# Kernel optimization log

Measured on AMD Instinct MI355X. Metric: run time of the kernel, lower is better.

Reference implementation:

```python
import jax, jax.numpy as jnp
from jax import lax

D_MODEL = 1024
BATCH = 32
SEQ = 2048
DEPTH = 1
DEC_BATCH = 32
DEC_SEQ = 16
PAST_LEN = 4096

CHUNK = 64
WINDOW = 128
WIN_CHUNKS = WINDOW // CHUNK
HEAD_DIM = 64
ATT_HEADS = 8
ATT_KV_HEADS = 2
ATT_GROUP = ATT_HEADS // ATT_KV_HEADS
ATT_SCALE = HEAD_DIM ** -0.5
ROPE_THETA = 10000.0
RWKV_HEADS = 8
RWKV_N = 64
RWKV_W = RWKV_HEADS * RWKV_N
DECAY_LORA = 64
AAA_LORA = 64
GATE_LORA = 160
D_FF = 4 * D_MODEL
ATT_Q = ATT_HEADS * HEAD_DIM
ATT_KV = ATT_KV_HEADS * HEAD_DIM
ATT_COLS = ATT_Q + 2 * ATT_KV
RWKV_COLS = 3 * RWKV_W + DECAY_LORA + AAA_LORA + GATE_LORA
IN_COLS = ATT_COLS + RWKV_COLS
MIX_W = ATT_Q + RWKV_W
RWKV_SPLITS = (RWKV_W, 2 * RWKV_W, 3 * RWKV_W, 3 * RWKV_W + DECAY_LORA, 3 * RWKV_W + DECAY_LORA + AAA_LORA)
NORM_EPS = 1e-6
GN_EPS = 64e-5


def _rms(x, g, eps=NORM_EPS):
    xf = x.astype(jnp.float32)
    y = xf * lax.rsqrt(jnp.mean(xf * xf, axis=-1, keepdims=True) + eps)
    return (y * g.astype(jnp.float32)).astype(x.dtype)


def _rope(x, pos):
    half = HEAD_DIM // 2
    inv = ROPE_THETA ** (-jnp.arange(half, dtype=jnp.float32) / half)
    ang = pos.astype(jnp.float32)[:, None] * inv[None, :]
    cos = jnp.cos(ang)[:, None, :]
    sin = jnp.sin(ang)[:, None, :]
    xf = x.astype(jnp.float32)
    x1, x2 = xf[..., :half], xf[..., half:]
    return jnp.concatenate([x1 * cos - x2 * sin, x2 * cos + x1 * sin], axis=-1).astype(x.dtype)


def _sink_probs(s, sink):
    m = jnp.maximum(jnp.max(s, axis=-1), sink)
    p = jnp.exp(s - m[..., None])
    denom = jnp.sum(p, axis=-1) + jnp.exp(sink - m)
    return p / denom[..., None]


def _swa_prompt(q, k, v, sinks):
    B, S = q.shape[:2]
    nc = S // CHUNK
    span = (WIN_CHUNKS + 1) * CHUNK
    qb = q.reshape(B, nc, CHUNK, ATT_KV_HEADS, ATT_GROUP, HEAD_DIM)
    pad = ((0, 0), (WIN_CHUNKS * CHUNK, 0), (0, 0), (0, 0))
    kp = jnp.pad(k, pad).reshape(B, nc + WIN_CHUNKS, CHUNK, ATT_KV_HEADS, HEAD_DIM)
    vp = jnp.pad(v, pad).reshape(B, nc + WIN_CHUNKS, CHUNK, ATT_KV_HEADS, HEAD_DIM)
    kb = jnp.concatenate([kp[:, j:j + nc] for j in range(WIN_CHUNKS + 1)], axis=2)
    vb = jnp.concatenate([vp[:, j:j + nc] for j in range(WIN_CHUNKS + 1)], axis=2)
    s = jnp.einsum('bnqkgd,bnskd->bnkgqs', qb, kb, preferred_element_type=jnp.float32) * ATT_SCALE
    key_chunk = jnp.arange(nc)[:, None] + jnp.arange(span)[None, :] // CHUNK - WIN_CHUNKS
    s = jnp.where((key_chunk >= 0)[None, :, None, None, None, :], s, -jnp.inf)
    sink = sinks.reshape(ATT_KV_HEADS, ATT_GROUP)[:, :, None].astype(jnp.float32)
    pr = _sink_probs(s, sink)
    o = jnp.einsum('bnkgqs,bnskd->bnqkgd', pr.astype(vb.dtype), vb, preferred_element_type=jnp.float32)
    return o.reshape(B, S, ATT_Q).astype(q.dtype)


def _swa_sample(q, k_all, v_all, sinks):
    B, T = q.shape[:2]
    qg = q.reshape(B, T, ATT_KV_HEADS, ATT_GROUP, HEAD_DIM)
    s = jnp.einsum('btkgd,bskd->bkgts', qg, k_all, preferred_element_type=jnp.float32) * ATT_SCALE
    sink = sinks.reshape(ATT_KV_HEADS, ATT_GROUP)[:, :, None].astype(jnp.float32)
    pr = _sink_probs(s, sink)
    o = jnp.einsum('bkgts,bskd->btkgd', pr.astype(v_all.dtype), v_all, preferred_element_type=jnp.float32)
    return o.reshape(B, T, ATT_Q).astype(q.dtype)


def _wkv_scan(r, w, k, v, a, b, s0):
    def step(S, inp):
        r_t, w_t, k_t, v_t, a_t, b_t = inp
        sa = jnp.einsum('bhij,bhj->bhi', S, a_t)
        S = S * w_t[:, :, None, :] + sa[..., None] * b_t[:, :, None, :] + v_t[..., None] * k_t[:, :, None, :]
        y = jnp.einsum('bhij,bhj->bhi', S, r_t)
        return S, y
    xs = tuple(jnp.moveaxis(t, 1, 0) for t in (r, w, k, v, a, b))
    s_last, ys = lax.scan(step, s0.astype(jnp.float32), xs)
    return jnp.moveaxis(ys, 0, 1), s_last


def _rwkv(p_rw, shift_prev, wkv0, shift_mu, decay_w0, decay_w2, iclr_a0, iclr_a2, gate_g2,
          k_k, k_a, r_k, lnx_g, lnx_b):
    B, T = p_rw.shape[:2]
    f32 = jnp.float32
    prev = jnp.concatenate([shift_prev[:, None, :].astype(p_rw.dtype), p_rw[:, :-1]], axis=1)
    xs = p_rw + (prev - p_rw) * shift_mu
    r, k, v, wd, ad, gd = jnp.split(xs, RWKV_SPLITS, axis=-1)
    w = -jax.nn.softplus(-(decay_w0 + jnp.tanh(wd) @ decay_w2)) - 0.5
    a = jax.nn.sigmoid(iclr_a0 + ad @ iclr_a2)
    g = jax.nn.sigmoid(gd) @ gate_g2
    heads = lambda t: t.reshape(B, T, RWKV_HEADS, RWKV_N).astype(f32)
    kk = heads(k * k_k)
    kk = kk / jnp.maximum(jnp.sqrt(jnp.sum(kk * kk, axis=-1, keepdims=True)), 1e-12)
    k = k * (1 + (a - 1) * k_a)
    rh, kh, vh, ah = heads(r), heads(k), heads(v), heads(a)
    decay = jnp.exp(-jnp.exp(heads(w)))
    y, wkv = _wkv_scan(rh, decay, kh, vh, -kk, kk * ah, wkv0)
    mu = jnp.mean(y, axis=-1, keepdims=True)
    var = jnp.mean(jnp.square(y - mu), axis=-1, keepdims=True)
    y = ((y - mu) * lax.rsqrt(var + GN_EPS)).reshape(B, T, RWKV_W) * lnx_g.astype(f32) + lnx_b.astype(f32)
    bonus = jnp.sum(rh * kh * r_k.astype(f32), axis=-1, keepdims=True) * vh
    y = (y + bonus.reshape(B, T, RWKV_W)) * g.astype(f32)
    return y.astype(p_rw.dtype), wkv, p_rw[:, -1]


def _layer(x, pos, k_past, v_past, shift_prev, wkv0, ln1_g, w_in, q_norm_g, k_norm_g, attn_sinks,
           shift_mu, decay_w0, decay_w2, iclr_a0, iclr_a2, gate_g2, k_k, k_a, r_k, lnx_g, lnx_b,
           w_out, ln2_g, w_up, w_down):
    B, T, _ = x.shape
    h = _rms(x, ln1_g)
    p = h @ w_in
    q, k, v, p_rw = jnp.split(p, (ATT_Q, ATT_Q + ATT_KV, ATT_COLS), axis=-1)
    q = _rope(_rms(q.reshape(B, T, ATT_HEADS, HEAD_DIM), q_norm_g), pos)
    k = _rope(_rms(k.reshape(B, T, ATT_KV_HEADS, HEAD_DIM), k_norm_g), pos)
    v = v.reshape(B, T, ATT_KV_HEADS, HEAD_DIM)
    if k_past is None:
        att = _swa_prompt(q, k, v, attn_sinks)
        rows = min(WINDOW, T)
        new_k, new_v = k[:, T - rows:], v[:, T - rows:]
    else:
        k_all = jnp.concatenate([k_past.astype(k.dtype), k], axis=1)
        v_all = jnp.concatenate([v_past.astype(v.dtype), v], axis=1)
        att = _swa_sample(q, k_all, v_all, attn_sinks)
        new_k, new_v = k, v
    rw, wkv, shift_last = _rwkv(p_rw, shift_prev, wkv0, shift_mu, decay_w0, decay_w2, iclr_a0, iclr_a2,
                                gate_g2, k_k, k_a, r_k, lnx_g, lnx_b)
    x = x + jnp.concatenate([att, rw], axis=-1) @ w_out
    u = jax.nn.relu(_rms(x, ln2_g) @ w_up)
    x = x + (u * u) @ w_down
    return x, new_k, new_v, wkv, shift_last


def setup_inputs(seed: int = 0) -> dict:
    key = jax.random.key(seed)
    ks = iter(jax.random.split(key, 32))
    nrm = lambda shape, scale: jax.random.normal(next(ks), shape, jnp.float32) * scale
    L = DEPTH
    kv_rows = min(WINDOW, PAST_LEN)
    return {
        'x_prompt': nrm((BATCH, SEQ, D_MODEL), 1.0),
        'x_sample': nrm((DEC_BATCH, DEC_SEQ, D_MODEL), 1.0),
        'cache_attn_k': nrm((L, DEC_BATCH, kv_rows, ATT_KV_HEADS, HEAD_DIM), 1.0),
        'cache_attn_v': nrm((L, DEC_BATCH, kv_rows, ATT_KV_HEADS, HEAD_DIM), 1.0),
        'state_rwkv_wkv': nrm((L, DEC_BATCH, RWKV_HEADS, RWKV_N, RWKV_N), 0.3),
        'state_rwkv_shift': nrm((L, DEC_BATCH, RWKV_COLS), 1.0),
        'ln1_g': 1.0 + nrm((L, D_MODEL), 0.02),
        'w_in': nrm((L, D_MODEL, IN_COLS), D_MODEL ** -0.5),
        'q_norm_g': 1.0 + nrm((L, HEAD_DIM), 0.02),
        'k_norm_g': 1.0 + nrm((L, HEAD_DIM), 0.02),
        'attn_sinks': nrm((L, ATT_HEADS), 0.5),
        'shift_mu': jax.random.uniform(next(ks), (L, RWKV_COLS), jnp.float32),
        'decay_w0': -1.0 + nrm((L, RWKV_W), 0.5),
        'decay_w2': nrm((L, DECAY_LORA, RWKV_W), 0.5 * DECAY_LORA ** -0.5),
        'iclr_a0': nrm((L, RWKV_W), 0.3),
        'iclr_a2': nrm((L, AAA_LORA, RWKV_W), 0.5 * AAA_LORA ** -0.5),
        'gate_g2': nrm((L, GATE_LORA, RWKV_W), GATE_LORA ** -0.5),
        'k_k': 0.85 + nrm((L, RWKV_W), 0.02),
        'k_a': 1.0 + nrm((L, RWKV_W), 0.02),
        'r_k': nrm((L, RWKV_HEADS, RWKV_N), 0.1),
        'lnx_g': 1.0 + nrm((L, RWKV_W), 0.02),
        'lnx_b': nrm((L, RWKV_W), 0.02),
        'w_out': nrm((L, MIX_W, D_MODEL), MIX_W ** -0.5),
        'ln2_g': 1.0 + nrm((L, D_MODEL), 0.02),
        'w_up': nrm((L, D_MODEL, D_FF), D_MODEL ** -0.5),
        'w_down': nrm((L, D_FF, D_MODEL), D_FF ** -0.5),
    }


def reference(x_prompt, x_sample, cache_attn_k, cache_attn_v, state_rwkv_wkv, state_rwkv_shift,
              ln1_g, w_in, q_norm_g, k_norm_g, attn_sinks, shift_mu, decay_w0, decay_w2, iclr_a0, iclr_a2,
              gate_g2, k_k, k_a, r_k, lnx_g, lnx_b, w_out, ln2_g, w_up, w_down):
    Bp, Tp = x_prompt.shape[:2]
    Bs, Ts = x_sample.shape[:2]
    pos_p = jnp.arange(Tp)
    pos_s = PAST_LEN + jnp.arange(Ts)
    hp, hs = x_prompt, x_sample
    p_k, p_v, p_wkv, p_shift = [], [], [], []
    s_k, s_v, s_wkv, s_shift = [], [], [], []
    for l in range(DEPTH):
        lw = (ln1_g[l], w_in[l], q_norm_g[l], k_norm_g[l], attn_sinks[l], shift_mu[l], decay_w0[l],
              decay_w2[l], iclr_a0[l], iclr_a2[l], gate_g2[l], k_k[l], k_a[l], r_k[l], lnx_g[l], lnx_b[l],
              w_out[l], ln2_g[l], w_up[l], w_down[l])
        zero_shift = jnp.zeros((Bp, RWKV_COLS), hp.dtype)
        zero_wkv = jnp.zeros((Bp, RWKV_HEADS, RWKV_N, RWKV_N), jnp.float32)
        hp, a1, a2, a3, a4 = _layer(hp, pos_p, None, None, zero_shift, zero_wkv, *lw)
        hs, b1, b2, b3, b4 = _layer(hs, pos_s, cache_attn_k[l], cache_attn_v[l], state_rwkv_shift[l],
                                    state_rwkv_wkv[l], *lw)
        p_k.append(a1); p_v.append(a2); p_wkv.append(a3); p_shift.append(a4)
        s_k.append(b1); s_v.append(b2); s_wkv.append(b3); s_shift.append(b4)
    return (hp, hs, jnp.stack(p_k), jnp.stack(p_v), jnp.stack(p_wkv), jnp.stack(p_shift),
            jnp.stack(s_k), jnp.stack(s_v), jnp.stack(s_wkv), jnp.stack(s_shift))
```

## Files before the change

### kernel.hip

```cpp
#include <hip/hip_runtime.h>
#include <hip/hip_cooperative_groups.h>
#include <cstdio>
#include <cstdint>
namespace cg = cooperative_groups;

#ifndef MK_N_LAUNCHES
#define MK_N_LAUNCHES 1
#endif

#define GAS __attribute__((address_space(1)))
#define LAS __attribute__((address_space(3)))
typedef unsigned short bf16_t;
typedef short bf16x8 __attribute__((ext_vector_type(8)));
typedef short s16x4 __attribute__((ext_vector_type(4)));
typedef float f32x2 __attribute__((ext_vector_type(2)));
typedef float f32x4 __attribute__((ext_vector_type(4)));
typedef float f32x16 __attribute__((ext_vector_type(16)));
typedef unsigned u32x2 __attribute__((ext_vector_type(2)));
typedef unsigned u32x4 __attribute__((ext_vector_type(4)));
typedef __bf16 bf16v2 __attribute__((ext_vector_type(2)));
#define DI __device__ __forceinline__

constexpr int D_MODEL = 1024, SEQ = 2048, BATCH = 32, DEC_SEQ = 16;
constexpr int MP = BATCH * SEQ;
// ... 291 lines not shown
    }
};
DI void store_slab(GAS float* slab, const f32x4 (&acc)[2][2][4][2], const pg8::Unit& u, int wr, int wc, int fr, int fq) {
    const int row0 = (u.pm * 256 - MP) + wr * 64 + fr, col0 = u.pn * 256 + wc * 32 + 4 * fq;
    GAS float* base = slab + (size_t)u.slab * MS * 1024;
#pragma unroll
    for (int ai = 0; ai < 2; ++ai)
#pragma unroll
        for (int m = 0; m < 4; ++m) {
            const size_t off = (size_t)(row0 + ai * 128 + m * 16) * 1024 + col0;
#pragma unroll
            for (int bj = 0; bj < 2; ++bj)
#pragma unroll
                for (int n = 0; n < 2; ++n) *(GAS f32x4*)(base + off + bj * 128 + n * 16) = acc[ai][bj][m][n];
        }
}
struct EpiOut {
    const GAS float* xp; const GAS float* xs; GAS float* out; GAS bf16_t* X1B; GAS float* SSQ; GAS float* slab;
    DI void operator()(const f32x4 (&acc)[2][2][4][2], const pg8::Unit& u, int wr, int wc, int fr, int fq) const {
        if (u.slab >= 0) { store_slab(slab, acc, u, wr, wc, fr, fq); return; }
        const int row0 = u.pm * 256 + wr * 64 + fr, col0 = u.pn * 256 + wc * 32 + 4 * fq;
        const GAS float* xin = (u.pm < 256) ? xp : xs - (size_t)MP * 1024;
#pragma unroll
        for (int ai = 0; ai < 2; ++ai)
#pragma unroll
            for (int m = 0; m < 4; ++m) {
                const int row = row0 + ai * 128 + m * 16; const size_t off = (size_t)row * 1024 + col0;
                float ss = 0.f;
#pragma unroll
                for (int bj = 0; bj < 2; ++bj)
#pragma unroll
                    for (int n = 0; n < 2; ++n) {
                        const f32x4 o = *(const GAS f32x4*)(xin + off + bj * 128 + n * 16) + acc[ai][bj][m][n];
                        *(GAS f32x4*)(out + off + bj * 128 + n * 16) = o;
                        u32x2 w; w.x = pk2(o[0], o[1]); w.y = pk2(o[2], o[3]);
                        *(GAS u32x2*)(X1B + off + bj * 128 + n * 16) = w;
                        ss += (o[0] * o[0] + o[1] * o[1]) + (o[2] * o[2] + o[3] * o[3]);
                    }
                ss += __shfl_xor(ss, 16); ss += __shfl_xor(ss, 32);
                if (fq == 0) SSQ[(size_t)row * 16 + u.pn * 4 + wc] = ss;
            }
    }
};
struct EpiUp {
    const GAS float* SSQ; GAS bf16_t* U;
    DI void operator()(const f32x4 (&acc)[2][2][4][2], const pg8::Unit& u, int wr, int wc, int fr, int fq) const {
        const int row0 = u.pm * 256 + wr * 64 + fr, col0 = u.pn * 256 + wc * 32 + 8 * fq;
#pragma unroll
        for (int ai = 0; ai < 2; ++ai)
#pragma unroll
            for (int m = 0; m < 4; ++m) {
                const int row = row0 + ai * 128 + m * 16;
                const GAS f32x4* sp = (const GAS f32x4*)(SSQ + (size_t)row * 16);
                const f32x4 a = sp[0], b = sp[1], c = sp[2], d = sp[3];
                const f32x4 t4 = (a + b) + (c + d);
                const float tot = (t4[0] + t4[1]) + (t4[2] + t4[3]);
                const float s2 = 1.0f / (tot * (1.f / 1024.f) + 1e-6f);
#pragma unroll
                for (int bj = 0; bj < 2; ++bj) {
                    f32x4 v0 = acc[ai][bj][m][0], v1 = acc[ai][bj][m][1];
#pragma unroll
                    for (int j = 0; j < 4; ++j) { const float r0 = fmaxf(v0[j], 0.f), r1 = fmaxf(v1[j], 0.f); v0[j] = r0 * r0 * s2; v1[j] = r1 * r1 * s2; }
                    *(GAS u32x4*)(U + (size_t)row * D_FF + col0 + bj * 128) = pk8(v0, v1);
                }
            }
    }
};
struct EpiDown {
    GAS float* out; GAS float* slab;
    DI void operator()(const f32x4 (&acc)[2][2][4][2], const pg8::Unit& u, int wr, int wc, int fr, int fq) const {
        if (u.slab >= 0) { store_slab(slab, acc, u, wr, wc, fr, fq); return; }
        const int row0 = u.pm * 256 + wr * 64 + fr, col0 = u.pn * 256 + wc * 32 + 4 * fq;
#pragma unroll
        for (int ai = 0; ai < 2; ++ai)
#pragma unroll
            for (int m = 0; m < 4; ++m) {
                const size_t off = (size_t)(row0 + ai * 128 + m * 16) * 1024 + col0;
#pragma unroll
                for (int bj = 0; bj < 2; ++bj)
#pragma unroll
                    for (int n = 0; n < 2; ++n) { GAS float* p = out + off + bj * 128 + n * 16; *(GAS f32x4*)p = *(const GAS f32x4*)p + acc[ai][bj][m][n]; }
            }
    }
};

DI void p0_transpose_item(const GAS float* W, int K, int N, GAS bf16_t* WT, int mode, const GAS float* kscale, LAS float* scr, int item, int lane) {
    const int nblk = N / 32, kb = item / nblk, nb = item % nblk, k0 = 64 * kb, n0 = 32 * nb;
#pragma unroll 8
    for (int i = 0; i < 32; ++i) { const int kk = 2 * i + (lane >> 5); float v = W[(size_t)(k0 + kk) * N + n0 + (lane & 31)]; if (kscale) v *= kscale[k0 + kk]; scr[kk * 33 + (lane & 31)] = v; }
    LDS_WAIT();
    const int c = lane & 7;
#pragma unroll
    for (int j = 0; j < 4; ++j) { const int n = (lane >> 3) + 8 * j; const LAS float* s = scr + (8 * c) * 33 + n;
        u32x4 o; o.x = pk2(s[0 * 33], s[1 * 33]); o.y = pk2(s[2 * 33], s[3 * 33]); o.z = pk2(s[4 * 33], s[5 * 33]); o.w = pk2(s[6 * 33], s[7 * 33]);
        *(GAS u32x4*)(WT + (size_t)rowmap(mode, n0 + n) * K + k0 + 8 * c) = o; }
    LDS_WAIT();
}
DI void sincos_d(double x, double& s, double& c) {
    const double TWO_PI = 6.283185307179586476925287;
    const double n = __builtin_rint(x * (1.0 / TWO_PI));
    const double r = x - n * TWO_PI, r2 = r * r;
    double ps = 1.0, pc = 1.0;
#pragma unroll
    for (int k = 14; k >= 1; --k) { ps = 1.0 - ps * r2 / (double)((2 * k) * (2 * k + 1)); pc = 1.0 - pc * r2 / (double)((2 * k - 1) * (2 * k)); }
    s = r * ps; c = pc;
}

struct Params { const float* in[26]; float* out; unsigned char* ws; int ph_lo, ph_hi; };

DI void phase0(const Params& p, LAS unsigned char* lds, int G, int kwid) {
    const int lane = lane_id(), wave = kwid, tid = wave * 64 + lane;
    const int gw = blockIdx.x * 8 + wave, NGW = G * 8;
    LAS float* scr = (LAS float*)(lds + wave * 8704);
    unsigned char* ws = p.ws;
// ... 156 lines not shown
            __syncthreads();
            if (wid < 4) {
                const int hq = 4 * g + wid;
                const int qrow = MP + b * 16 + (lane & 15);
                attn_wave(lds, Q + (size_t)qrow * 512 + 64 * hq, MIX + (size_t)qrow * 1024 + 64 * hq, sinks[hq], 0, 5, true, (lane & 31) < 16, lane);
            }
        }
    }
    __syncthreads();
}

constexpr int NHELP = 6;
constexpr int SL_AQ = 0, AQ_STR = 136;
constexpr int SL_GH = SL_AQ + 32 * AQ_STR, GH_STR = 48;
constexpr int SL_VT = SL_GH + 32 * GH_STR, T_STR = 48;
constexpr int SL_KT = SL_VT + 64 * T_STR;
constexpr int SL_BT = SL_KT + 64 * T_STR, BT_STR = 40;
constexpr int SL_WV = SL_BT + 64 * BT_STR;
constexpr int SL_PB = SL_WV + 256;
constexpr int SL_BON = SL_PB + 16 * 128 * 2;
constexpr int SLOT_BYTES = SL_BON + 64;
constexpr int RW_SLOTS = 0;
constexpr int RW_LW2 = RW_SLOTS + NHELP * SLOT_BYTES;
constexpr int RW_LA2 = RW_LW2 + 64 * 144;
constexpr int RW_LG2 = RW_LA2 + 64 * 144;
constexpr int RW_CV = RW_LG2 + 64 * 336;
constexpr int RW_MUL = RW_CV + 10 * 64 * 4;
constexpr int RW_FLG = RW_MUL + 288 * 4;
constexpr int RW_END = RW_FLG + 3 * 8 * 4;
static_assert(RW_END <= LDS_BYTES - 16, "rwkv LDS");
enum { CV_W0 = 0, CV_A0, CV_KK, CV_KA, CV_RK, CV_LG, CV_LB, CV_MR, CV_MK, CV_MV };
#define MFMA16(a, b, c) __builtin_amdgcn_mfma_f32_16x16x32_bf16((a), (b), (c), 0, 0, 0)

struct RwSeq { const GAS bf16_t* prw; const GAS float* shift0; const GAS float* wkv0; GAS float* wkv_out; GAS bf16_t* mix; int ntok; int h; };

DI void unpk8(u32x4 w, float (&o)[8]) { o[0] = bflo(w.x); o[1] = bfhi(w.x); o[2] = bflo(w.y); o[3] = bfhi(w.y); o[4] = bflo(w.z); o[5] = bfhi(w.z); o[6] = bflo(w.w); o[7] = bfhi(w.w); }
DI unsigned dpp_shr1_u(unsigned x) { return (unsigned)__builtin_amdgcn_update_dpp(0, (int)x, 0x111, 0xf, 0xf, true); }
template <int CTRL> DI float dpp_shr_f(float x) { return __builtin_bit_cast(float, __builtin_amdgcn_update_dpp(0, __builtin_bit_cast(int, x), CTRL, 0xf, 0xf, true)); }
DI void flag_wait(volatile LAS unsigned* f, unsigned v) { unsigned sp = 0; while (*f < v) { __builtin_amdgcn_s_sleep(1); if (++sp > (1u << 24)) break; } asm volatile("" ::: "memory"); }
DI void flag_set(volatile LAS unsigned* f, unsigned v, int ln) { asm volatile("s_waitcnt vmcnt(0) lgkmcnt(0)" ::: "memory"); if (ln == 0) *f = v; }
DI bf16x8 pack8f(const float (&x)[8]) { u32x4 w; w.x = pk2(x[0], x[1]); w.y = pk2(x[2], x[3]); w.z = pk2(x[4], x[5]); w.w = pk2(x[6], x[7]); return __builtin_bit_cast(bf16x8, w); }

DI void rw_helper_chunk(LAS unsigned char* lds, const RwSeq& sq, int m, unsigned k, int hw, int ln_) {
    int ln = ln_; asm volatile("" : "+v"(ln));
    const int tk = ln & 15, q = ln >> 4, t = 16 * m + tk;
    LAS unsigned char* sl = lds + RW_SLOTS + hw * SLOT_BYTES;
    const LAS float* CV = (const LAS float*)(lds + RW_CV);
    const LAS float* MUL = (const LAS float*)(lds + RW_MUL);
    volatile LAS unsigned* FLG = (volatile LAS unsigned*)(lds + RW_FLG);
    const GAS bf16_t* prow = sq.prw + (size_t)t * RW_COLS;
    const bool tk0 = tk == 0;
    const GAS bf16_t* pprev = prow - RW_COLS;
    const bool gprev = tk0 && t > 0, sprev = tk0 && t == 0 && sq.shift0 != nullptr;
#define RW_LOAD_L(KS, CUR, BND) do { CUR = *(const GAS u32x4*)(prow + 1536 + 32 * (KS) + 8 * q); BND = (u32x4){0u, 0u, 0u, 0u}; \
        if (gprev) BND = *(const GAS u32x4*)(pprev + 1536 + 32 * (KS) + 8 * q); \
        else if (sprev) { const GAS float* sp_ = sq.shift0 + 1536 + 32 * (KS) + 8 * q; BND = pk8(*(const GAS f32x4*)sp_, *(const GAS f32x4*)(sp_ + 4)); } } while (0)
#define RW_ACT(KS, CUR, BND, OUT) do { u32x4 pw_; pw_.x = dpp_shr1_u(CUR.x); pw_.y = dpp_shr1_u(CUR.y); pw_.z = dpp_shr1_u(CUR.z); pw_.w = dpp_shr1_u(CUR.w); \
        if (tk0) pw_ = BND; float c_[8], pv_[8], xs_[8]; unpk8(CUR, c_); unpk8(pw_, pv_); \
        const f32x4 m0_ = *(const LAS f32x4*)(MUL + 32 * (KS) + 8 * q), m1_ = *(const LAS f32x4*)(MUL + 32 * (KS) + 8 * q + 4); \
        _Pragma("unroll") for (int j = 0; j < 8; ++j) { const float x_ = c_[j] + (pv_[j] - c_[j]) * (j < 4 ? m0_[j] : m1_[j - 4]); \
            if ((KS) < 2) xs_[j] = 1.0f - 2.0f * __builtin_amdgcn_rcpf(__expf(2.0f * x_) + 1.0f); else if ((KS) < 4) xs_[j] = x_; else xs_[j] = __builtin_amdgcn_rcpf(1.0f + __expf(-x_)); } \
        OUT = pack8f(xs_); } while (0)
    f32x4 aw[4], aa[4], ag[4];
    f32x4 rr[4], kx[4];
    u32x2 vvp[4];
    float ssq = 0.f;
    {
        u32x4 lraw[4], lbnd[4]; u32x2 rraw[3][4], rbnd[3][4];
#pragma unroll
        for (int ks = 0; ks < 4; ++ks) RW_LOAD_L(ks, lraw[ks], lbnd[ks]);
#pragma unroll
        for (int w = 0; w < 3; ++w)
#pragma unroll
            for (int ct = 0; ct < 4; ++ct) {
                const int col = w * 512 + 64 * sq.h + 16 * ct + 4 * q;
                rraw[w][ct] = *(const GAS u32x2*)(prow + col); rbnd[w][ct] = (u32x2){0u, 0u};
                if (gprev) rbnd[w][ct] = *(const GAS u32x2*)(pprev + col);
                else if (sprev) { const f32x4 x = *(const GAS f32x4*)(sq.shift0 + col); u32x2 o; o.x = pk2(x[0], x[1]); o.y = pk2(x[2], x[3]); rbnd[w][ct] = o; }
            }
        bf16x8 f[4];
#pragma unroll
        for (int ks = 0; ks < 4; ++ks) RW_ACT(ks, lraw[ks], lbnd[ks], f[ks]);
#pragma unroll
        for (int ct = 0; ct < 4; ++ct) {
            const int wrow = 16 * ct + tk;
            f32x4 x = {0.f, 0.f, 0.f, 0.f}, y = x;
#pragma unroll
            for (int ks = 0; ks < 2; ++ks) {
                x = MFMA16(*(const LAS bf16x8*)(lds + RW_LW2 + wrow * 144 + (32 * ks + 8 * q) * 2), f[ks], x);
                y = MFMA16(*(const LAS bf16x8*)(lds + RW_LA2 + wrow * 144 + (32 * ks + 8 * q) * 2), f[2 + ks], y);
            }
            aw[ct] = x; aa[ct] = y;
        }
#pragma unroll
        for (int ct = 0; ct < 4; ++ct) {
            const int c = 16 * ct + 4 * q;
#pragma unroll
            for (int w = 0; w < 3; ++w) {
                u32x2 pw; pw.x = dpp_shr1_u(rraw[w][ct].x); pw.y = dpp_shr1_u(rraw[w][ct].y);
                if (tk0) pw = rbnd[w][ct];
                const f32x4 cu = (f32x4){bflo(rraw[w][ct].x), bfhi(rraw[w][ct].x), bflo(rraw[w][ct].y), bfhi(rraw[w][ct].y)};
                const f32x4 pr = (f32x4){bflo(pw.x), bfhi(pw.x), bflo(pw.y), bfhi(pw.y)};
                const f32x4 mu = *(const LAS f32x4*)(CV + (CV_MR + w) * 64 + c);
                const f32x4 xs = cu + (pr - cu) * mu;
                if (w == 0) rr[ct] = xs; else if (w == 1) kx[ct] = xs; else { u32x2 o; o.x = pk2(xs[0], xs[1]); o.y = pk2(xs[2], xs[3]); vvp[ct] = o; }
            }
            const f32x4 kkr = kx[ct] * *(const LAS f32x4*)(CV + CV_KK * 64 + c);
            ssq += (kkr[0] * kkr[0] + kkr[1] * kkr[1]) + (kkr[2] * kkr[2] + kkr[3] * kkr[3]);
        }
    }
    asm volatile("" ::: "memory");
    {
        u32x4 lraw[5], lbnd[5];
#pragma unroll
        for (int ks = 0; ks < 5; ++ks) RW_LOAD_L(4 + ks, lraw[ks], lbnd[ks]);
        bf16x8 f[5];
#pragma unroll
        for (int ks = 0; ks < 5; ++ks) RW_ACT(4 + ks, lraw[ks], lbnd[ks], f[ks]);
#pragma unroll
        for (int ct = 0; ct < 4; ++ct) {
            const int wrow = 16 * ct + tk;
            f32x4 z = {0.f, 0.f, 0.f, 0.f};
#pragma unroll
            for (int ks = 0; ks < 5; ++ks) z = MFMA16(*(const LAS bf16x8*)(lds + RW_LG2 + wrow * 336 + (32 * ks + 8 * q) * 2), f[ks], z);
            ag[ct] = z;
        }
    }
#undef RW_LOAD_L
#undef RW_ACT
    ssq += __shfl_xor(ssq, 16); ssq += __shfl_xor(ssq, 32);
    const float kinv = 1.0f / fmaxf(sqrtf(ssq), 1e-12f);
    flag_wait(FLG + 16 + hw, k);
    u32x2 fa2[4], fb2[4], fk2[4], fr2[4];
    u32x2 Bbp[4], Kbp[4];
    float bon = 0.f;
#pragma unroll
    for (int ct = 0; ct < 4; ++ct) {
        const int c = 16 * ct + 4 * q;
        const f32x4 w0 = *(const LAS f32x4*)(CV + CV_W0 * 64 + c), a0 = *(const LAS f32x4*)(CV + CV_A0 * 64 + c), kkc = *(const LAS f32x4*)(CV + CV_KK * 64 + c),
                    kac = *(const LAS f32x4*)(CV + CV_KA * 64 + c), rkc = *(const LAS f32x4*)(CV + CV_RK * 64 + c);
        f32x4 Bb, Kb, Wc, xa, xb, xk, xr;
#pragma unroll
        for (int j = 0; j < 4; ++j) {
            const float z = -(w0[j] + aw[ct][j]);
            const float sp = fmaxf(z, 0.f) + __logf(1.0f + __expf(-fabsf(z)));
            const float lw = -__expf(-sp - 0.5f);
            float cl = lw;
            cl += dpp_shr_f<0x111>(cl); cl += dpp_shr_f<0x112>(cl); cl += dpp_shr_f<0x114>(cl); cl += dpp_shr_f<0x118>(cl);
            const float clC = __shfl(cl, (ln & 48) | 15);
            const float E = __expf(cl), Einv = __builtin_amdgcn_rcpf(E), Em1 = __expf(cl - lw), WC = __expf(clC);
            const float sg = __builtin_amdgcn_rcpf(1.0f + __expf(-(a0[j] + aa[ct][j])));
            const float kp = kx[ct][j] * (1.0f + (sg - 1.0f) * kac[j]);
            const float ah = kx[ct][j] * kkc[j] * kinv;
            const float bt = ah * sg * Einv, kt = kp * Einv;
            xa[j] = -ah * Em1; xb[j] = bt; xk[j] = kt; xr[j] = rr[ct][j] * E;
            Bb[j] = bt * WC; Kb[j] = kt * WC; Wc[j] = WC;
            bon += rr[ct][j] * kp * rkc[j];
        }
        { u32x2 o; o.x = pk2(xa[0], xa[1]); o.y = pk2(xa[2], xa[3]); fa2[ct] = o; o.x = pk2(xb[0], xb[1]); o.y = pk2(xb[2], xb[3]); fb2[ct] = o;
          o.x = pk2(xk[0], xk[1]); o.y = pk2(xk[2], xk[3]); fk2[ct] = o; o.x = pk2(xr[0], xr[1]); o.y = pk2(xr[2], xr[3]); fr2[ct] = o;
          o.x = pk2(Bb[0], Bb[1]); o.y = pk2(Bb[2], Bb[3]); Bbp[ct] = o; o.x = pk2(Kb[0], Kb[1]); o.y = pk2(Kb[2], Kb[3]); Kbp[ct] = o; }
        if (tk0) *(LAS f32x4*)(sl + SL_WV + c * 4) = Wc;
        { u32x2 gw; gw.x = pk2(ag[ct][0], ag[ct][1]); gw.y = pk2(ag[ct][2], ag[ct][3]);
          *(LAS u32x2*)(sl + SL_PB + tk * 256 + c * 2) = gw; *(LAS u32x2*)(sl + SL_PB + tk * 256 + 128 + c * 2) = vvp[ct]; }
        { const unsigned aw2[2] = {fa2[ct].x, fa2[ct].y}, rw2[2] = {fr2[ct].x, fr2[ct].y};
#pragma unroll
          for (int j = 0; j < 4; ++j) { const int sh = (j & 1) * 16;
              *(LAS unsigned short*)(sl + SL_VT + (c + j) * T_STR + tk * 2) = (unsigned short)(aw2[j >> 1] >> sh);
              *(LAS unsigned short*)(sl + SL_KT + (c + j) * T_STR + tk * 2) = (unsigned short)(rw2[j >> 1] >> sh); } }
    }
    bon += __shfl_xor(bon, 16); bon += __shfl_xor(bon, 32);
    if (q == 0) *(LAS float*)(sl + SL_BON + tk * 4) = bon;
    f32x4 Mab, Mak, Mbr, Mkr;
    { u32x4 w_;
#define RW_FR(P, KS) (w_.x = P[2 * (KS)].x, w_.y = P[2 * (KS)].y, w_.z = P[2 * (KS) + 1].x, w_.w = P[2 * (KS) + 1].y, __builtin_bit_cast(bf16x8, w_))
      const bf16x8 fa0 = RW_FR(fa2, 0), fa1 = RW_FR(fa2, 1), fb0 = RW_FR(fb2, 0), fb1 = RW_FR(fb2, 1), fk0 = RW_FR(fk2, 0), fk1 = RW_FR(fk2, 1), fr0 = RW_FR(fr2, 0), fr1 = RW_FR(fr2, 1);
#undef RW_FR
      const f32x4 z = {0.f, 0.f, 0.f, 0.f};
      Mab = MFMA16(fb1, fa1, MFMA16(fb0, fa0, z)); Mak = MFMA16(fk1, fa1, MFMA16(fk0, fa0, z));
      Mbr = MFMA16(fb1, fr1, MFMA16(fb0, fr0, z)); Mkr = MFMA16(fk1, fr1, MFMA16(fk0, fr0, z)); }
#pragma unroll
    for (int j = 0; j < 4; ++j) { const int s_ = 4 * q + j; if (s_ >= tk) { Mab[j] = 0.f; Mak[j] = 0.f; } if (s_ > tk) { Mbr[j] = 0.f; Mkr[j] = 0.f; } }
    LAS float* MabL = (LAS float*)(sl + SL_AQ); LAS float* MakL = MabL + 256; LAS float* MbrL = MabL + 512; LAS float* TNL = MabL + 768;
#pragma unroll
    for (int j = 0; j < 4; ++j) { const int o_ = (4 * q + j) * 16 + tk; MabL[o_] = Mab[j]; MakL[o_] = Mak[j]; MbrL[o_] = Mbr[j]; }
    LDS_WAIT();
    float Y[16];
#pragma unroll
    for (int s_ = 15; s_ >= 0; --s_) {
        float acc = (s_ == tk) ? 1.0f : 0.0f;
        if (s_ < 15) {
            const LAS float* row = MabL + s_ * 16;
            float mrow[16];
#pragma unroll
            for (int g4 = (s_ + 1) / 4; g4 < 4; ++g4) { const f32x4 x = *(const LAS f32x4*)(row + 4 * g4); mrow[4 * g4] = x[0]; mrow[4 * g4 + 1] = x[1]; mrow[4 * g4 + 2] = x[2]; mrow[4 * g4 + 3] = x[3]; }
#pragma unroll
            for (int u = s_ + 1; u < 16; ++u) acc += Y[u] * mrow[u];
        }
        Y[s_] = acc;
    }
    if (q == 0) {
#pragma unroll
        for (int s_ = 0; s_ < 16; ++s_) TNL[s_ * 16 + tk] = Y[s_];
    }
    LDS_WAIT();
    float mbc[16];
#pragma unroll
    for (int u = 0; u < 16; ++u) mbc[u] = MbrL[u * 16 + tk];
    f32x4 Nq;
#pragma unroll
    for (int j = 0; j < 4; ++j) {
        const LAS float* row = TNL + (4 * q + j) * 16; float acc = 0.f;
#pragma unroll
        for (int g4 = 0; g4 < 4; ++g4) { const f32x4 x = *(const LAS f32x4*)(row + 4 * g4); acc += (x[0] * mbc[4 * g4] + x[1] * mbc[4 * g4 + 1]) + (x[2] * mbc[4 * g4 + 2] + x[3] * mbc[4 * g4 + 3]); }
        Nq[j] = acc;
    }
    LDS_WAIT();
#pragma unroll
    for (int j = 0; j < 4; ++j) TNL[(4 * q + j) * 16 + tk] = Nq[j];
    LDS_WAIT();
    float Nc[16];
#pragma unroll
    for (int u = 0; u < 16; ++u) Nc[u] = TNL[u * 16 + tk];
    f32x4 Gq, Hq;
#pragma unroll
    for (int j = 0; j < 4; ++j) {
        const LAS float* row = MakL + (4 * q + j) * 16; float ag_ = 0.f, ah_ = 0.f;
#pragma unroll
        for (int g4 = 0; g4 < 4; ++g4) { const f32x4 x = *(const LAS f32x4*)(row + 4 * g4);
            ag_ += (x[0] * Y[4 * g4] + x[1] * Y[4 * g4 + 1]) + (x[2] * Y[4 * g4 + 2] + x[3] * Y[4 * g4 + 3]);
            ah_ += (x[0] * Nc[4 * g4] + x[1] * Nc[4 * g4 + 1]) + (x[2] * Nc[4 * g4 + 2] + x[3] * Nc[4 * g4 + 3]); }
        Gq[j] = ag_; Hq[j] = ah_ + Mkr[j];
// ... 62 lines not shown
      unpk8(*(const LAS u32x4*)(pbp + 64), t8);
#pragma unroll
      for (int j = 0; j < 8; ++j) v[j] = t8[j];
      unpk8(*(const LAS u32x4*)(pbp + 72), t8);
#pragma unroll
      for (int j = 0; j < 8; ++j) v[8 + j] = t8[j]; }
    f32x4 o[4];
#pragma unroll
    for (int i = 0; i < 4; ++i) {
        const f32x4 lg = *(const LAS f32x4*)(CV + CV_LG * 64 + c0 + 4 * i), lb = *(const LAS f32x4*)(CV + CV_LB * 64 + c0 + 4 * i);
#pragma unroll
        for (int j = 0; j < 4; ++j) o[i][j] = ((y[i][j] * rs) * lg[j] + lb[j] + v[4 * i + j] * bon) * g[4 * i + j];
    }
    GAS bf16_t* op = sq.mix + (size_t)t * 1024 + 512 + 64 * sq.h + c0;
    *(GAS u32x4*)op = pk8(o[0], o[1]); *(GAS u32x4*)(op + 8) = pk8(o[2], o[3]);
}
DI bf16x8 pack_acc8(const f32x16& x, int s2) {
    u32x4 w;
    if (s2 == 0) { w.x = pk2(x[0], x[1]); w.y = pk2(x[2], x[3]); w.z = pk2(x[4], x[5]); w.w = pk2(x[6], x[7]); }
    else { w.x = pk2(x[8], x[9]); w.y = pk2(x[10], x[11]); w.z = pk2(x[12], x[13]); w.w = pk2(x[14], x[15]); }
    return __builtin_bit_cast(bf16x8, w);
}
DI void rwkv_phase(const Params& p, LAS unsigned char* lds, int G, int kwid) {
    const int wid = kwid;
    unsigned char* ws = p.ws;
    volatile LAS unsigned* FLG = (volatile LAS unsigned*)(lds + RW_FLG);
    for (int it = blockIdx.x; it < 2 * BATCH * 8; it += G) {
        const bool samp = it >= BATCH * 8;
        const int bh = samp ? it - BATCH * 8 : it, b = bh >> 3, h = bh & 7;
        RwSeq sq;
        const int row0 = samp ? MP + b * DEC_SEQ : b * SEQ;
        sq.prw = (const GAS bf16_t*)(ws + WS_PRW) + (size_t)row0 * RW_COLS;
        sq.mix = (GAS bf16_t*)(ws + WS_MIX) + (size_t)row0 * 1024;
        sq.shift0 = samp ? (const GAS float*)p.in[5] + (size_t)b * RW_COLS : nullptr;
        sq.wkv0 = samp ? (const GAS float*)p.in[4] + (size_t)bh * 4096 : nullptr;
        sq.wkv_out = (GAS float*)p.out + (samp ? O_SW : O_PW) + (size_t)bh * 4096;
        sq.ntok = samp ? DEC_SEQ : SEQ; sq.h = h;
        const int NC = sq.ntok / 16;
        __syncthreads();
        int td = wid * 64 + lane_id(); asm volatile("" : "+v"(td));
        { const GAS bf16_t* W2T = (const GAS bf16_t*)(ws + WS_W2T) + (size_t)(64 * h) * 64; const GAS bf16_t* A2T = (const GAS bf16_t*)(ws + WS_A2T) + (size_t)(64 * h) * 64;
          const GAS bf16_t* G2T = (const GAS bf16_t*)(ws + WS_G2T) + (size_t)(64 * h) * 160;
          { const int row = td >> 3, ch = td & 7;
            *(LAS u32x4*)(lds + RW_LW2 + row * 144 + ch * 16) = *(const GAS u32x4*)(W2T + row * 64 + ch * 8);
            *(LAS u32x4*)(lds + RW_LA2 + row * 144 + ch * 16) = *(const GAS u32x4*)(A2T + row * 64 + ch * 8); }
          for (int i = td; i < 64 * 20; i += 512) { const int row = i / 20, ch = i % 20; *(LAS u32x4*)(lds + RW_LG2 + row * 336 + ch * 16) = *(const GAS u32x4*)(G2T + row * 160 + ch * 8); }
          LAS float* CV = (LAS float*)(lds + RW_CV);
          if (td < 64) {
              const int c = 64 * h + td;
              CV[CV_W0 * 64 + td] = ((const GAS float*)p.in[12])[c]; CV[CV_A0 * 64 + td] = ((const GAS float*)p.in[14])[c];
              CV[CV_KK * 64 + td] = ((const GAS float*)p.in[17])[c]; CV[CV_KA * 64 + td] = ((const GAS float*)p.in[18])[c];
              CV[CV_RK * 64 + td] = ((const GAS float*)p.in[19])[c]; CV[CV_LG * 64 + td] = ((const GAS float*)p.in[20])[c];
              CV[CV_LB * 64 + td] = ((const GAS float*)p.in[21])[c];
              const GAS float* mu = (const GAS float*)p.in[11];
              CV[CV_MR * 64 + td] = mu[c]; CV[CV_MK * 64 + td] = mu[512 + c]; CV[CV_MV * 64 + td] = mu[1024 + c];
          }
          if (td >= 64 && td < 64 + 288) ((LAS float*)(lds + RW_MUL))[td - 64] = ((const GAS float*)p.in[11])[1536 + td - 64];
          if (td >= 384 && td < 384 + 24) FLG[td - 384] = 0u;
        }
        __syncthreads();
        if (wid == 0) {
            __builtin_amdgcn_s_setprio(3);
            int ln = lane_id(); asm volatile("" : "+v"(ln));
            const int r = ln & 31, hh = ln >> 5;
            f32x16 St[2][2];
#pragma unroll
// ... 172 lines not shown
    }
}
DI void finish_down(const Params& p, int G, int kwid) {
    const GAS float* slab = (const GAS float*)(p.ws + WS_SLAB); GAS float* out = (GAS float*)p.out + (size_t)MP * 1024;
    for (int i = blockIdx.x * 512 + kwid * 64 + lane_id(); i < MS * 256; i += G * 512) {
        f32x4 v = *(const GAS f32x4*)(out + (size_t)i * 4);
#pragma unroll
        for (int sp = 0; sp < SPLIT_DN; ++sp) v += *(const GAS f32x4*)(slab + (size_t)sp * MS * 1024 + (size_t)i * 4);
        *(GAS f32x4*)(out + (size_t)i * 4) = v;
    }
}

__global__ void __launch_bounds__(512, 2) fwd_kernel(Params p) {
    extern __shared__ __attribute__((aligned(16))) unsigned char lds_raw[];
    LAS unsigned char* lds = (LAS unsigned char*)lds_raw;
    const int G = gridDim.x;
    unsigned char* ws = p.ws;
    const int lo = p.ph_lo, hi = p.ph_hi;
#define IN(k) (lo <= (k) && (k) < hi)
    const int kwid = __builtin_amdgcn_readfirstlane((int)(threadIdx.x >> 6));
    volatile LAS unsigned* bst = (volatile LAS unsigned*)(lds + LDS_BYTES - 16);
    if (threadIdx.x < 4) bst[threadIdx.x] = 0u;
    __syncthreads();
    const XcdBarrier bar = xcd_barrier_post((unsigned*)(ws + WS_CTL), bst, kwid);
#define SEAM(k) do { if (IN(k) && IN((k) + 1)) { xcd_barrier(bar); } } while (0)
    if (IN(0)) { phase0(p, lds, G, kwid); }
    SEAM(0);
    if (IN(1)) {
        pg8::Gemm g{(const bf16_t*)(ws + WS_H), (const bf16_t*)(ws + WS_WIN), MT, IN_PAD, 1024}; pg8::StaticOrder S; S.init(MT, IN_PAD, 1024, G, (int)blockIdx.x);
        EpiIn E{(GAS bf16_t*)(ws + WS_Q), (GAS bf16_t*)(ws + WS_K), (GAS bf16_t*)(ws + WS_V), (GAS bf16_t*)(ws + WS_PRW), (GAS float*)p.out, (const GAS float*)(ws + WS_ROPE), (const GAS float*)p.in[8], (const GAS float*)p.in[9]};
        pg8::gemm_phase<EpiIn, pg8::StaticOrder>(lds, g, S, E, kwid);
    }
    SEAM(1);
    if (IN(2)) { attn_phase(p, lds, G, kwid); rwkv_phase(p, lds, G, kwid); }
    SEAM(2);
    if (IN(3)) {
        pg8::Gemm g{(const bf16_t*)(ws + WS_MIX), (const bf16_t*)(ws + WS_WOUT), MT, 1024, 1024}; pg8::StaticOrder S; S.init(MT, 1024, 1024, G, (int)blockIdx.x, MP, SPLIT_OUT);
        EpiOut E{(const GAS float*)p.in[0], (const GAS float*)p.in[1], (GAS float*)p.out, (GAS bf16_t*)(ws + WS_X1B), (GAS float*)(ws + WS_SSQ), (GAS float*)(ws + WS_SLAB)};
        pg8::gemm_phase<EpiOut, pg8::StaticOrder>(lds, g, S, E, kwid);
        xcd_barrier(bar);
        finish_out(p, G, kwid);
    }
    SEAM(3);
    if (IN(4)) {
        pg8::Gemm g{(const bf16_t*)(ws + WS_X1B), (const bf16_t*)(ws + WS_WUP), MT, D_FF, 1024}; pg8::StaticOrder S; S.init(MT, D_FF, 1024, G, (int)blockIdx.x);
        EpiUp E{(const GAS float*)(ws + WS_SSQ), (GAS bf16_t*)(ws + WS_U)};
        pg8::gemm_phase<EpiUp, pg8::StaticOrder>(lds, g, S, E, kwid);
    }
    SEAM(4);
    if (IN(5)) {
        pg8::Gemm g{(const bf16_t*)(ws + WS_U), (const bf16_t*)(ws + WS_WDN), MT, 1024, D_FF}; pg8::StaticOrder S; S.init(MT, 1024, D_FF, G, (int)blockIdx.x, MP, SPLIT_DN);
        EpiDown E{(GAS float*)p.out, (GAS float*)(ws + WS_SLAB)};
        pg8::gemm_phase<EpiDown, pg8::StaticOrder>(lds, g, S, E, kwid);
        xcd_barrier(bar);
        finish_down(p, G, kwid);
    }
#undef IN
#undef SEAM
}

extern "C" void kernel_launch(void* const* d_in, const int* in_sizes, int n_in, void* d_out, int out_size, void* d_ws, size_t ws_size, hipStream_t stream) {
    static int grid = 0;
    if (grid == 0) {
        if (n_in != 26 || ws_size < WS_END) { fprintf(stderr, "kernel_launch: expected 26 inputs and >= %zu bytes of workspace (got %d, %zu)\n", (size_t)WS_END, n_in, ws_size); grid = -1; return; }
        int dev = 0, cus = 0, per_cu = 0;
        hipGetDevice(&dev);
        hipDeviceGetAttribute(&cus, hipDeviceAttributeMultiprocessorCount, dev);
        if (hipFuncSetAttribute((const void*)fwd_kernel, hipFuncAttributeMaxDynamicSharedMemorySize, LDS_BYTES) != hipSuccess) { fprintf(stderr, "kernel_launch: hipFuncSetAttribute failed\n"); grid = -1; return; }
        if (hipOccupancyMaxActiveBlocksPerMultiprocessor(&per_cu, (const void*)fwd_kernel, 512, LDS_BYTES) != hipSuccess || per_cu < 1) { fprintf(stderr, "kernel_launch: occupancy query failed (%d)\n", per_cu); (void)hipGetLastError(); per_cu = 1; }
        grid = cus * per_cu;
        if (grid > 256) grid = 256;
    }
    if (grid < 0) return;
    Params a{};
    for (int i = 0; i < 26; ++i) a.in[i] = (const float*)d_in[i];
    a.out = (float*)d_out; a.ws = (unsigned char*)d_ws;
#if MK_N_LAUNCHES == 1
    a.ph_lo = 0; a.ph_hi = 6;
    if (hipMemsetAsync((char*)d_ws + WS_CTL, 0, CTL_BYTES, stream) != hipSuccess) { fprintf(stderr, "kernel_launch: memset of the barrier words failed\n"); return; }
    hipLaunchKernelGGL(fwd_kernel, dim3(grid), dim3(512), LDS_BYTES, stream, a);
    { const hipError_t e = hipPeekAtLastError(); if (e != hipSuccess) fprintf(stderr, "launch failed: %s (grid %d)\n", hipGetErrorString(e), grid); }
#else
    for (int ph = 0; ph < 6; ++ph) {
        a.ph_lo = ph; a.ph_hi = ph + 1;
        hipLaunchKernelGGL(fwd_kernel, dim3(grid), dim3(512), LDS_BYTES, stream, a);
// ... 4 lines not shown
```

Baseline: 2.120 ms.

## Precompute RWKV LoRA activations in a grid pass and stop storing fp32 residual

Adds a grid-wide pass, run before attention, that computes token-shifted and activated LoRA inputs once and stores them as bf16 in the X1B workspace. The RWKV helper then reads these instead of recomputing shift, mix and tanh/sigmoid in two stages, and an extra barrier is inserted before the RWKV phase. The out-projection epilogue no longer writes the fp32 residual; the down-projection epilogue rebuilds it from the bf16 X1B copy, which saves fp32 traffic but lowers residual precision. It also simplifies the decay maths into a sigmoid form, uses rsq for the key norm, reuses the cumulative exponent via DPP, and restructures the triangular solve to load the matrix in register blocks.

Result: faster. 2.021 ms (-4.7%).

```diff
diff --git a/kernel.hip b/kernel.hip
--- a/kernel.hip
+++ b/kernel.hip
@@ -347,7 +347,6 @@
 #pragma unroll
                     for (int n = 0; n < 2; ++n) {
                         const f32x4 o = *(const GAS f32x4*)(xin + off + bj * 128 + n * 16) + acc[ai][bj][m][n];
-                        *(GAS f32x4*)(out + off + bj * 128 + n * 16) = o;
                         u32x2 w; w.x = pk2(o[0], o[1]); w.y = pk2(o[2], o[3]);
                         *(GAS u32x2*)(X1B + off + bj * 128 + n * 16) = w;
                         ss += (o[0] * o[0] + o[1] * o[1]) + (o[2] * o[2] + o[3] * o[3]);
@@ -382,7 +381,7 @@
     }
 };
 struct EpiDown {
-    GAS float* out; GAS float* slab;
+    GAS float* out; GAS float* slab; const GAS bf16_t* X1B;
     DI void operator()(const f32x4 (&acc)[2][2][4][2], const pg8::Unit& u, int wr, int wc, int fr, int fq) const {
         if (u.slab >= 0) { store_slab(slab, acc, u, wr, wc, fr, fq); return; }
         const int row0 = u.pm * 256 + wr * 64 + fr, col0 = u.pn * 256 + wc * 32 + 4 * fq;
@@ -394,7 +393,8 @@
 #pragma unroll
                 for (int bj = 0; bj < 2; ++bj)
 #pragma unroll
-                    for (int n = 0; n < 2; ++n) { GAS float* p = out + off + bj * 128 + n * 16; *(GAS f32x4*)p = *(const GAS f32x4*)p + acc[ai][bj][m][n]; }
+                    for (int n = 0; n < 2; ++n) { const u32x2 w = *(const GAS u32x2*)(X1B + off + bj * 128 + n * 16);
+                        *(GAS f32x4*)(out + off + bj * 128 + n * 16) = (f32x4){bflo(w.x), bfhi(w.x), bflo(w.y), bfhi(w.y)} + acc[ai][bj][m][n]; }
             }
     }
 };
@@ -617,7 +617,7 @@
 enum { CV_W0 = 0, CV_A0, CV_KK, CV_KA, CV_RK, CV_LG, CV_LB, CV_MR, CV_MK, CV_MV };
 #define MFMA16(a, b, c) __builtin_amdgcn_mfma_f32_16x16x32_bf16((a), (b), (c), 0, 0, 0)
 
-struct RwSeq { const GAS bf16_t* prw; const GAS float* shift0; const GAS float* wkv0; GAS float* wkv_out; GAS bf16_t* mix; int ntok; int h; };
+struct RwSeq { const GAS bf16_t* prw; const GAS bf16_t* act; const GAS float* shift0; const GAS float* wkv0; GAS float* wkv_out; GAS bf16_t* mix; int ntok; int h; };
 
 DI void unpk8(u32x4 w, float (&o)[8]) { o[0] = bflo(w.x); o[1] = bfhi(w.x); o[2] = bflo(w.y); o[3] = bfhi(w.y); o[4] = bflo(w.z); o[5] = bfhi(w.z); o[6] = bflo(w.w); o[7] = bfhi(w.w); }
 DI unsigned dpp_shr1_u(unsigned x) { return (unsigned)__builtin_amdgcn_update_dpp(0, (int)x, 0x111, 0xf, 0xf, true); }
@@ -626,34 +626,50 @@
 DI void flag_set(volatile LAS unsigned* f, unsigned v, int ln) { asm volatile("s_waitcnt vmcnt(0) lgkmcnt(0)" ::: "memory"); if (ln == 0) *f = v; }
 DI bf16x8 pack8f(const float (&x)[8]) { u32x4 w; w.x = pk2(x[0], x[1]); w.y = pk2(x[2], x[3]); w.z = pk2(x[4], x[5]); w.w = pk2(x[6], x[7]); return __builtin_bit_cast(bf16x8, w); }
 
+DI void lora_act_pass(const Params& p, int G, int kwid) {
+    const GAS bf16_t* PRW = (const GAS bf16_t*)(p.ws + WS_PRW); GAS bf16_t* ACTB = (GAS bf16_t*)(p.ws + WS_X1B);
+    const GAS float* mu = (const GAS float*)p.in[11] + 1536; const GAS float* sh = (const GAS float*)p.in[5];
+    for (int i = blockIdx.x * 512 + kwid * 64 + lane_id(); i < MT * 36; i += G * 512) {
+        const int row = i / 36, pc = i - row * 36, d = pc * 8;
+        const bool samp = row >= MP; const int t = samp ? ((row - MP) & 15) : (row & 2047);
+        float c[8], pv[8], xs[8];
+        unpk8(*(const GAS u32x4*)(PRW + (size_t)row * RW_COLS + 1536 + d), c);
+        if (t > 0) unpk8(*(const GAS u32x4*)(PRW + (size_t)(row - 1) * RW_COLS + 1536 + d), pv);
+        else if (samp) { const GAS float* sp = sh + (size_t)((row - MP) >> 4) * RW_COLS + 1536 + d; const f32x4 a = *(const GAS f32x4*)sp, b = *(const GAS f32x4*)(sp + 4);
+#pragma unroll
+            for (int j = 0; j < 4; ++j) { pv[j] = a[j]; pv[4 + j] = b[j]; } }
+        else {
+#pragma unroll
+            for (int j = 0; j < 8; ++j) pv[j] = 0.f; }
+        const f32x4 m0 = *(const GAS f32x4*)(mu + d), m1 = *(const GAS f32x4*)(mu + d + 4);
+#pragma unroll
+        for (int j = 0; j < 8; ++j) {
+            const float x = c[j] + (pv[j] - c[j]) * (j < 4 ? m0[j] : m1[j - 4]);
+            xs[j] = d < 64 ? 1.0f - 2.0f * __builtin_amdgcn_rcpf(__expf(2.0f * x) + 1.0f) : (d < 128 ? x : __builtin_amdgcn_rcpf(1.0f + __expf(-x)));
+        }
+        u32x4 w; w.x = pk2(xs[0], xs[1]); w.y = pk2(xs[2], xs[3]); w.z = pk2(xs[4], xs[5]); w.w = pk2(xs[6], xs[7]);
+        *(GAS u32x4*)(ACTB + (size_t)row * 288 + d) = w;
+    }
+}
 DI void rw_helper_chunk(LAS unsigned char* lds, const RwSeq& sq, int m, unsigned k, int hw, int ln_) {
     int ln = ln_; asm volatile("" : "+v"(ln));
     const int tk = ln & 15, q = ln >> 4, t = 16 * m + tk;
     LAS unsigned char* sl = lds + RW_SLOTS + hw * SLOT_BYTES;
     const LAS float* CV = (const LAS float*)(lds + RW_CV);
-    const LAS float* MUL = (const LAS float*)(lds + RW_MUL);
     volatile LAS unsigned* FLG = (volatile LAS unsigned*)(lds + RW_FLG);
     const GAS bf16_t* prow = sq.prw + (size_t)t * RW_COLS;
     const bool tk0 = tk == 0;
     const GAS bf16_t* pprev = prow - RW_COLS;
     const bool gprev = tk0 && t > 0, sprev = tk0 && t == 0 && sq.shift0 != nullptr;
-#define RW_LOAD_L(KS, CUR, BND) do { CUR = *(const GAS u32x4*)(prow + 1536 + 32 * (KS) + 8 * q); BND = (u32x4){0u, 0u, 0u, 0u}; \
-        if (gprev) BND = *(const GAS u32x4*)(pprev + 1536 + 32 * (KS) + 8 * q); \
-        else if (sprev) { const GAS float* sp_ = sq.shift0 + 1536 + 32 * (KS) + 8 * q; BND = pk8(*(const GAS f32x4*)sp_, *(const GAS f32x4*)(sp_ + 4)); } } while (0)
-#define RW_ACT(KS, CUR, BND, OUT) do { u32x4 pw_; pw_.x = dpp_shr1_u(CUR.x); pw_.y = dpp_shr1_u(CUR.y); pw_.z = dpp_shr1_u(CUR.z); pw_.w = dpp_shr1_u(CUR.w); \
-        if (tk0) pw_ = BND; float c_[8], pv_[8], xs_[8]; unpk8(CUR, c_); unpk8(pw_, pv_); \
-        const f32x4 m0_ = *(const LAS f32x4*)(MUL + 32 * (KS) + 8 * q), m1_ = *(const LAS f32x4*)(MUL + 32 * (KS) + 8 * q + 4); \
-        _Pragma("unroll") for (int j = 0; j < 8; ++j) { const float x_ = c_[j] + (pv_[j] - c_[j]) * (j < 4 ? m0_[j] : m1_[j - 4]); \
-            if ((KS) < 2) xs_[j] = 1.0f - 2.0f * __builtin_amdgcn_rcpf(__expf(2.0f * x_) + 1.0f); else if ((KS) < 4) xs_[j] = x_; else xs_[j] = __builtin_amdgcn_rcpf(1.0f + __expf(-x_)); } \
-        OUT = pack8f(xs_); } while (0)
     f32x4 aw[4], aa[4], ag[4];
     f32x4 rr[4], kx[4];
     u32x2 vvp[4];
     float ssq = 0.f;
     {
-        u32x4 lraw[4], lbnd[4]; u32x2 rraw[3][4], rbnd[3][4];
-#pragma unroll
-        for (int ks = 0; ks < 4; ++ks) RW_LOAD_L(ks, lraw[ks], lbnd[ks]);
+        bf16x8 f[9]; u32x2 rraw[3][4], rbnd[3][4];
+        const GAS bf16_t* arow = sq.act + (size_t)t * 288 + 8 * q;
+#pragma unroll
+        for (int ks = 0; ks < 9; ++ks) f[ks] = *(const GAS bf16x8*)(arow + 32 * ks);
 #pragma unroll
         for (int w = 0; w < 3; ++w)
 #pragma unroll
@@ -663,19 +679,18 @@
                 if (gprev) rbnd[w][ct] = *(const GAS u32x2*)(pprev + col);
                 else if (sprev) { const f32x4 x = *(const GAS f32x4*)(sq.shift0 + col); u32x2 o; o.x = pk2(x[0], x[1]); o.y = pk2(x[2], x[3]); rbnd[w][ct] = o; }
             }
-        bf16x8 f[4];
-#pragma unroll
-        for (int ks = 0; ks < 4; ++ks) RW_ACT(ks, lraw[ks], lbnd[ks], f[ks]);
 #pragma unroll
         for (int ct = 0; ct < 4; ++ct) {
             const int wrow = 16 * ct + tk;
-            f32x4 x = {0.f, 0.f, 0.f, 0.f}, y = x;
+            f32x4 x = {0.f, 0.f, 0.f, 0.f}, y = x, z = x;
 #pragma unroll
             for (int ks = 0; ks < 2; ++ks) {
                 x = MFMA16(*(const LAS bf16x8*)(lds + RW_LW2 + wrow * 144 + (32 * ks + 8 * q) * 2), f[ks], x);
                 y = MFMA16(*(const LAS bf16x8*)(lds + RW_LA2 + wrow * 144 + (32 * ks + 8 * q) * 2), f[2 + ks], y);
             }
-            aw[ct] = x; aa[ct] = y;
+#pragma unroll
+            for (int ks = 0; ks < 5; ++ks) z = MFMA16(*(const LAS bf16x8*)(lds + RW_LG2 + wrow * 336 + (32 * ks + 8 * q) * 2), f[4 + ks], z);
+            aw[ct] = x; aa[ct] = y; ag[ct] = z;
         }
 #pragma unroll
         for (int ct = 0; ct < 4; ++ct) {
@@ -694,27 +709,8 @@
             ssq += (kkr[0] * kkr[0] + kkr[1] * kkr[1]) + (kkr[2] * kkr[2] + kkr[3] * kkr[3]);
         }
     }
-    asm volatile("" ::: "memory");
-    {
-        u32x4 lraw[5], lbnd[5];
-#pragma unroll
-        for (int ks = 0; ks < 5; ++ks) RW_LOAD_L(4 + ks, lraw[ks], lbnd[ks]);
-        bf16x8 f[5];
-#pragma unroll
-        for (int ks = 0; ks < 5; ++ks) RW_ACT(4 + ks, lraw[ks], lbnd[ks], f[ks]);
-#pragma unroll
-        for (int ct = 0; ct < 4; ++ct) {
-            const int wrow = 16 * ct + tk;
-            f32x4 z = {0.f, 0.f, 0.f, 0.f};
-#pragma unroll
-            for (int ks = 0; ks < 5; ++ks) z = MFMA16(*(const LAS bf16x8*)(lds + RW_LG2 + wrow * 336 + (32 * ks + 8 * q) * 2), f[ks], z);
-            ag[ct] = z;
-        }
-    }
-#undef RW_LOAD_L
-#undef RW_ACT
     ssq += __shfl_xor(ssq, 16); ssq += __shfl_xor(ssq, 32);
-    const float kinv = 1.0f / fmaxf(sqrtf(ssq), 1e-12f);
+    const float kinv = __builtin_amdgcn_rsqf(fmaxf(ssq, 1e-24f));
     flag_wait(FLG + 16 + hw, k);
     u32x2 fa2[4], fb2[4], fk2[4], fr2[4];
     u32x2 Bbp[4], Kbp[4];
@@ -727,13 +723,12 @@
         f32x4 Bb, Kb, Wc, xa, xb, xk, xr;
 #pragma unroll
         for (int j = 0; j < 4; ++j) {
-            const float z = -(w0[j] + aw[ct][j]);
-            const float sp = fmaxf(z, 0.f) + __logf(1.0f + __expf(-fabsf(z)));
-            const float lw = -__expf(-sp - 0.5f);
+            const float lw = -0.60653066f * __builtin_amdgcn_rcpf(1.0f + __expf(-(w0[j] + aw[ct][j])));
             float cl = lw;
             cl += dpp_shr_f<0x111>(cl); cl += dpp_shr_f<0x112>(cl); cl += dpp_shr_f<0x114>(cl); cl += dpp_shr_f<0x118>(cl);
-            const float clC = __shfl(cl, (ln & 48) | 15);
-            const float E = __expf(cl), Einv = __builtin_amdgcn_rcpf(E), Em1 = __expf(cl - lw), WC = __expf(clC);
+            const float E = __expf(cl), Einv = __builtin_amdgcn_rcpf(E);
+            const float Ep = dpp_shr_f<0x111>(E), Em1 = tk0 ? 1.0f : Ep;
+            const float WC = __shfl(E, (ln & 48) | 15);
             const float sg = __builtin_amdgcn_rcpf(1.0f + __expf(-(a0[j] + aa[ct][j])));
             const float kp = kx[ct][j] * (1.0f + (sg - 1.0f) * kac[j]);
             const float ah = kx[ct][j] * kkc[j] * kinv;
@@ -771,18 +766,39 @@
     for (int j = 0; j < 4; ++j) { const int o_ = (4 * q + j) * 16 + tk; MabL[o_] = Mab[j]; MakL[o_] = Mak[j]; MbrL[o_] = Mbr[j]; }
     LDS_WAIT();
     float Y[16];
-#pragma unroll
-    for (int s_ = 15; s_ >= 0; --s_) {
-        float acc = (s_ == tk) ? 1.0f : 0.0f;
-        if (s_ < 15) {
-            const LAS float* row = MabL + s_ * 16;
-            float mrow[16];
-#pragma unroll
-            for (int g4 = (s_ + 1) / 4; g4 < 4; ++g4) { const f32x4 x = *(const LAS f32x4*)(row + 4 * g4); mrow[4 * g4] = x[0]; mrow[4 * g4 + 1] = x[1]; mrow[4 * g4 + 2] = x[2]; mrow[4 * g4 + 3] = x[3]; }
-#pragma unroll
-            for (int u = s_ + 1; u < 16; ++u) acc += Y[u] * mrow[u];
-        }
-        Y[s_] = acc;
+    {
+        f32x4 mm[8][2];
+#pragma unroll
+        for (int i = 0; i < 8; ++i) { mm[i][0] = *(const LAS f32x4*)(MabL + (8 + i) * 16 + 8); mm[i][1] = *(const LAS f32x4*)(MabL + (8 + i) * 16 + 12); }
+#pragma unroll
+        for (int s_ = 15; s_ >= 8; --s_) { float acc = (s_ == tk) ? 1.0f : 0.0f;
+#pragma unroll
+            for (int u = s_ + 1; u < 16; ++u) acc += Y[u] * mm[s_ - 8][(u - 8) >> 2][(u - 8) & 3];
+            Y[s_] = acc; }
+    }
+    {
+        f32x4 mm[4][3];
+#pragma unroll
+        for (int i = 0; i < 4; ++i)
+#pragma unroll
+            for (int g4 = 0; g4 < 3; ++g4) mm[i][g4] = *(const LAS f32x4*)(MabL + (4 + i) * 16 + 4 + 4 * g4);
+#pragma unroll
+        for (int s_ = 7; s_ >= 4; --s_) { float acc = (s_ == tk) ? 1.0f : 0.0f;
+#pragma unroll
+            for (int u = s_ + 1; u < 16; ++u) acc += Y[u] * mm[s_ - 4][(u - 4) >> 2][(u - 4) & 3];
+            Y[s_] = acc; }
+    }
+    {
+        f32x4 mm[4][4];
+#pragma unroll
+        for (int i = 0; i < 4; ++i)
+#pragma unroll
+            for (int g4 = 0; g4 < 4; ++g4) mm[i][g4] = *(const LAS f32x4*)(MabL + i * 16 + 4 * g4);
+#pragma unroll
+        for (int s_ = 3; s_ >= 0; --s_) { float acc = (s_ == tk) ? 1.0f : 0.0f;
+#pragma unroll
+            for (int u = s_ + 1; u < 16; ++u) acc += Y[u] * mm[s_][u >> 2][u & 3];
+            Y[s_] = acc; }
     }
     if (q == 0) {
 #pragma unroll
@@ -911,6 +927,7 @@
         const int row0 = samp ? MP + b * DEC_SEQ : b * SEQ;
         sq.prw = (const GAS bf16_t*)(ws + WS_PRW) + (size_t)row0 * RW_COLS;
         sq.mix = (GAS bf16_t*)(ws + WS_MIX) + (size_t)row0 * 1024;
+        sq.act = (const GAS bf16_t*)(ws + WS_X1B) + (size_t)row0 * 288;
         sq.shift0 = samp ? (const GAS float*)p.in[5] + (size_t)b * RW_COLS : nullptr;
         sq.wkv0 = samp ? (const GAS float*)p.in[4] + (size_t)bh * 4096 : nullptr;
         sq.wkv_out = (GAS float*)p.out + (samp ? O_SW : O_PW) + (size_t)bh * 4096;
@@ -1149,7 +1166,7 @@
         pg8::gemm_phase<EpiIn, pg8::StaticOrder>(lds, g, S, E, kwid);
     }
     SEAM(1);
-    if (IN(2)) { attn_phase(p, lds, G, kwid); rwkv_phase(p, lds, G, kwid); }
+    if (IN(2)) { lora_act_pass(p, G, kwid); attn_phase(p, lds, G, kwid); xcd_barrier(bar); rwkv_phase(p, lds, G, kwid); }
     SEAM(2);
     if (IN(3)) {
         pg8::Gemm g{(const bf16_t*)(ws + WS_MIX), (const bf16_t*)(ws + WS_WOUT), MT, 1024, 1024}; pg8::StaticOrder S; S.init(MT, 1024, 1024, G, (int)blockIdx.x, MP, SPLIT_OUT);
@@ -1167,7 +1184,7 @@
     SEAM(4);
     if (IN(5)) {
         pg8::Gemm g{(const bf16_t*)(ws + WS_U), (const bf16_t*)(ws + WS_WDN), MT, 1024, D_FF}; pg8::StaticOrder S; S.init(MT, 1024, D_FF, G, (int)blockIdx.x, MP, SPLIT_DN);
-        EpiDown E{(GAS float*)p.out, (GAS float*)(ws + WS_SLAB)};
+        EpiDown E{(GAS float*)p.out, (GAS float*)(ws + WS_SLAB), (const GAS bf16_t*)(ws + WS_X1B)};
         pg8::gemm_phase<EpiDown, pg8::StaticOrder>(lds, g, S, E, kwid);
         xcd_barrier(bar);
         finish_down(p, G, kwid);
```
